# Kernel tuning notes

Hardware: AMD Instinct MI355X
Metric: run time of the kernel (lower is better)

The kernel has to match this reference:

```python
import math
import numpy as np
import jax
import jax.numpy as jnp
from jax import lax

D_MODEL = 1024
BATCH = 8
SEQ = 4096
DEPTH = 2

CTX_LEN = 256
GRID_W = 64
N_EVEN = (DEPTH + 1) // 2
N_ODD = DEPTH // 2
N_MOD = 9
D_FF = 2816
EPS = 1e-6

DA_HEADS = 4
DA_HD = 64
DA_VD = 2 * DA_HD
ML_HEADS = 4
ML_QK = 64
ML_V = 128
ML_CONV = 3
GLA_HEADS = 4
GLA_K = 128
GLA_V = 256
GLA_RANK = 16
GLA_TAU = 16.0

CHUNK = 64
Q_BLOCK = 128
ROPE_BASE = 10000.0
ROPE_AXIS = DA_HD // 2

EVEN_SPLITS = (DA_HEADS * 2 * DA_HD, DA_HEADS * 2 * DA_HD, DA_HEADS * DA_VD,
               2 * ML_HEADS * ML_QK, ML_HEADS * ML_V, ML_HEADS * ML_V, 4 * ML_HEADS)
EVEN_IN = sum(EVEN_SPLITS)
ODD_SPLITS = (GLA_HEADS * GLA_K, GLA_HEADS * GLA_K, GLA_HEADS * GLA_V, GLA_HEADS * GLA_V, 2 * GLA_RANK)
ODD_IN = sum(ODD_SPLITS)


def _split(p, sizes):
    idx = np.cumsum(sizes)[:-1].tolist()
    return jnp.split(p, idx, axis=-1)


def rms_norm(x, g):
    xf = x.astype(jnp.float32)
    y = xf * lax.rsqrt(jnp.mean(xf * xf, axis=-1, keepdims=True) + EPS)
    return y.astype(x.dtype) * g


def ada_norm(x, g, shift, scale):
    return rms_norm(x, g) * (1.0 + scale) + shift


def swiglu(h, w_in, w_out):
    a, b = jnp.split(h @ w_in, 2, axis=-1)
    return (jax.nn.silu(a) * b) @ w_out


def axial_rope_tables(rows, dtype):
    row = jnp.repeat(jnp.arange(rows), GRID_W).astype(jnp.float32)
    col = (jnp.arange(rows * GRID_W) % GRID_W).astype(jnp.float32)
    inv = ROPE_BASE ** (-jnp.arange(ROPE_AXIS // 2, dtype=jnp.float32) * 2.0 / ROPE_AXIS)
    ar = row[:, None] * inv
    ac = col[:, None] * inv
    return (jnp.cos(ar).astype(dtype), jnp.sin(ar).astype(dtype),
            jnp.cos(ac).astype(dtype), jnp.sin(ac).astype(dtype))


def _rope_1d(x, cos, sin):
    cos = cos[None, :, None, None, :]
    sin = sin[None, :, None, None, :]
    x1, x2 = jnp.split(x, 2, axis=-1)
    return jnp.concatenate([x1 * cos - x2 * sin, x2 * cos + x1 * sin], axis=-1)


def rope_2d(x, rope):
    cr, sr, cc, sc = rope
    xr, xc = jnp.split(x, 2, axis=-1)
    return jnp.concatenate([_rope_1d(xr, cr, sr), _rope_1d(xc, cc, sc)], axis=-1)


def diff_softmax_core(q, k, v, lam):
    s = jnp.einsum('bqhcd,bkhcd->bhcqk', q.astype(jnp.float32), k.astype(jnp.float32)) * (DA_HD ** -0.5)
    p = jax.nn.softmax(s, axis=-1)
    w = p[:, :, 0] - lam * p[:, :, 1]
    return jnp.einsum('bhqk,bkhe->bqhe', w, v.astype(jnp.float32))


def diff_attn_latent(q, k, v, lam):
    b, t, h, _, d = q.shape
    nb = t // Q_BLOCK
    qb = jnp.moveaxis(q.reshape(b, nb, Q_BLOCK, h, 2, d), 1, 0)
    out = lax.map(lambda qq: diff_softmax_core(qq, k, v, lam), qb)
    return jnp.moveaxis(out, 0, 1).reshape(b, t, h, -1)


def dw_conv(x, w, bias):
    ch = x.shape[-1]
    pad = ML_CONV // 2
    y = lax.conv_general_dilated(x, w[:, None, :].astype(x.dtype), window_strides=(1,),
                                 padding=((pad, pad),), dimension_numbers=('NWC', 'WIO', 'NWC'),
                                 feature_group_count=ch)
    return y + bias


def to_chunks(a):
    b, s, h = a.shape[:3]
    rest = a.shape[3:]
    a = a.reshape((b, s // CHUNK, CHUNK, h) + rest)
    return a.transpose((1, 0, 3, 2) + tuple(range(4, a.ndim)))


def from_chunks(y):
    nc, b, h, l = y.shape[:4]
    rest = y.shape[4:]
    y = y.transpose((1, 0, 3, 2) + tuple(range(4, y.ndim)))
    return y.reshape((b, nc * l, h) + rest)


def mlstm_scan(q, k, v, ig, lf, state):
    xs = tuple(to_chunks(a.astype(jnp.float32)) for a in (q, k, v, ig, lf))
    tril = jnp.tril(jnp.ones((CHUNK, CHUNK), dtype=bool))

    def step(carry, inp):
        cmat, nvec, m = carry
        qc, kc, vc, ic, fc = inp
        bcum = jnp.cumsum(fc, axis=-1)
        dmat = jnp.where(tril, bcum[..., :, None] - bcum[..., None, :] + ic[..., None, :], -jnp.inf)
        m_inter = bcum + m[..., None]
        m_t = jnp.maximum(m_inter, jnp.max(dmat, axis=-1))
        w_inter = jnp.exp(m_inter - m_t)
        s = jnp.einsum('bhtd,bhsd->bhts', qc, kc) * jnp.exp(dmat - m_t[..., None])
        num = jnp.einsum('bhts,bhse->bhte', s, vc) + w_inter[..., None] * jnp.einsum('bhtd,bhed->bhte', qc, cmat)
        den = jnp.sum(s, axis=-1) + w_inter * jnp.einsum('bhtd,bhd->bht', qc, nvec)
        h = num / jnp.maximum(jnp.abs(den), jnp.exp(-m_t))[..., None]
        bl = bcum[..., -1]
        g = bl[..., None] - bcum + ic
        m_new = jnp.maximum(bl + m, jnp.max(g, axis=-1))
        decay = jnp.exp(bl + m - m_new)
        wk = jnp.exp(g - m_new[..., None])
        cmat = decay[..., None, None] * cmat + jnp.einsum('bhs,bhse,bhsd->bhed', wk, vc, kc)
        nvec = decay[..., None] * nvec + jnp.einsum('bhs,bhsd->bhd', wk, kc)
        return (cmat, nvec, m_new), h

    state, hs = lax.scan(step, state, xs)
    return from_chunks(hs), state


def gla_scan(q, k, v, la, state):
    xs = tuple(to_chunks(a.astype(jnp.float32)) for a in (q, k, v, la))
    tril = jnp.tril(jnp.ones((CHUNK, CHUNK), dtype=bool))

    def step(smat, inp):
        qc, kc, vc, ac = inp
        bcum = jnp.cumsum(ac, axis=2)
        qe = qc * jnp.exp(bcum)
        ke = kc * jnp.exp(-bcum)
        a = jnp.where(tril, jnp.einsum('bhtd,bhsd->bhts', qe, ke), 0.0)
        o = jnp.einsum('bhts,bhse->bhte', a, vc) + jnp.einsum('bhtd,bhde->bhte', qe, smat)
        bl = bcum[:, :, -1]
        kd = kc * jnp.exp(bl[:, :, None] - bcum)
        smat = jnp.exp(bl)[..., None] * smat + jnp.einsum('bhsd,bhse->bhde', kd, vc)
        return smat, o

    state, os_ = lax.scan(step, state, xs)
    return from_chunks(os_), state


def bidir_scan(scan, qkv_c, qkv_x, gc_f, gc_b, gx_f, gx_b, st0, need_ctx):
    def rev(arrs):
        return tuple(jnp.flip(a, axis=1) for a in arrs)
    yc_f, s_f = scan(*qkv_c, *gc_f, st0)
    yc_b, s_b = scan(*rev(qkv_c), *rev(gc_b), st0)
    yx_f, _ = scan(*qkv_x, *gx_f, s_f)
    yx_b, _ = scan(*rev(qkv_x), *rev(gx_b), s_b)
    yx = yx_f + jnp.flip(yx_b, axis=1)
    yc = yc_f + jnp.flip(yc_b, axis=1) if need_ctx else None
    return yx, yc


def even_mixer(hx, hc, w_in, w_out, diff_lambda, diff_norm_g, conv_w, conv_b, gate_b, ml_norm_g,
               lam_init, rope, need_ctx):
    dt = hx.dtype
    px = _split(hx @ w_in, EVEN_SPLITS)
    pc = _split(hc @ w_in, EVEN_SPLITS)
    lp = diff_lambda.astype(jnp.float32)
    lam = jnp.exp(jnp.sum(lp[0] * lp[1])) - jnp.exp(jnp.sum(lp[2] * lp[3])) + lam_init

    def da_heads(p):
        b, t = p[0].shape[:2]
        return (p[0].reshape(b, t, DA_HEADS, 2, DA_HD), p[1].reshape(b, t, DA_HEADS, 2, DA_HD),
                p[2].reshape(b, t, DA_HEADS, DA_VD))

    def ml_heads(p):
        b, t = p[0].shape[:2]
        qk = jax.nn.silu(dw_conv(p[3], conv_w, conv_b))
        q, k = jnp.split(qk, 2, axis=-1)
        q = q.reshape(b, t, ML_HEADS, ML_QK) * (ML_QK ** -0.5)
        k = k.reshape(b, t, ML_HEADS, ML_QK)
        v = p[4].reshape(b, t, ML_HEADS, ML_V)
        g = (p[6] + gate_b.reshape(-1)).astype(jnp.float32).reshape(b, t, 4, ML_HEADS)
        fwd = (g[:, :, 0], jax.nn.log_sigmoid(g[:, :, 2]))
        bwd = (g[:, :, 1], jax.nn.log_sigmoid(g[:, :, 3]))
        return (q, k, v), fwd, bwd

    def merge(attn, mem, o_pre):
        b, t = attn.shape[:2]
        a = (rms_norm(attn, diff_norm_g) * (1.0 - lam_init)).reshape(b, t, -1)
        m = rms_norm(mem, ml_norm_g).reshape(b, t, -1) * jax.nn.sigmoid(o_pre)
        return jnp.concatenate([a, m], axis=-1).astype(dt) @ w_out

    qx, kx, vx = da_heads(px)
    qc, kc, vc = da_heads(pc)
    qx = rope_2d(qx, rope)
    kx = rope_2d(kx, rope)
    ax = diff_attn_latent(qx, jnp.concatenate([kc, kx], axis=1), jnp.concatenate([vc, vx], axis=1), lam)

    qkv_x, gx_f, gx_b = ml_heads(px)
    qkv_c, gc_f, gc_b = ml_heads(pc)
    bsz = hx.shape[0]
    st0 = (jnp.zeros((bsz, ML_HEADS, ML_V, ML_QK), jnp.float32),
           jnp.zeros((bsz, ML_HEADS, ML_QK), jnp.float32),
           jnp.zeros((bsz, ML_HEADS), jnp.float32))
    mx, mc = bidir_scan(mlstm_scan, qkv_c, qkv_x, gc_f, gc_b, gx_f, gx_b, st0, need_ctx)

    out_x = merge(ax, mx, px[5])
    out_c = merge(diff_softmax_core(qc, kc, vc, lam), mc, pc[5]) if need_ctx else None
    return out_x, out_c


def odd_mixer(hx, hc, w_in, w_out, w_gate, b_gate, norm_g, need_ctx):
    dt = hx.dtype
    px = _split(hx @ w_in, ODD_SPLITS)
    pc = _split(hc @ w_in, ODD_SPLITS)

    def heads(p):
        b, t = p[0].shape[:2]
        q = p[0].reshape(b, t, GLA_HEADS, GLA_K) * (GLA_K ** -0.5)
        k = p[1].reshape(b, t, GLA_HEADS, GLA_K)
        v = p[2].reshape(b, t, GLA_HEADS, GLA_V)
        lr_f, lr_b = jnp.split(p[4], 2, axis=-1)

        def decay(lr, d):
            z = (lr @ w_gate[d] + b_gate[d]).astype(jnp.float32)
            return (jax.nn.log_sigmoid(z) / GLA_TAU).reshape(b, t, GLA_HEADS, GLA_K)
        return (q, k, v), (decay(lr_f, 0),), (decay(lr_b, 1),)

    def merge(o, r):
        b, t = o.shape[:2]
        y = rms_norm(o, norm_g).reshape(b, t, -1) * jax.nn.silu(r)
        return y.astype(dt) @ w_out

    qkv_x, gx_f, gx_b = heads(px)
    qkv_c, gc_f, gc_b = heads(pc)
    st0 = jnp.zeros((hx.shape[0], GLA_HEADS, GLA_K, GLA_V), jnp.float32)
    ox, oc = bidir_scan(gla_scan, qkv_c, qkv_x, gc_f, gc_b, gx_f, gx_b, st0, need_ctx)
    out_x = merge(ox, px[3])
    out_c = merge(oc, pc[3]) if need_ctx else None
    return out_x, out_c


def setup_inputs(seed: int = 0) -> dict:
    key = jax.random.key(seed)
    ks = iter(jax.random.split(key, 32))

    def nrm(shape, scale):
        return jax.random.normal(next(ks), shape, jnp.float32) * scale

# ... rest of the reference not shown
```

## Files before the change

kernel.hip:

```cpp
#include <hip/hip_runtime.h>
#include <hip/hip_cooperative_groups.h>
#include <cstdio>
#include <type_traits>
namespace cg = cooperative_groups;

#ifndef ONE_LAUNCH
#define ONE_LAUNCH 1
#endif

#define DI __device__ __forceinline__
#define LAS __attribute__((address_space(3)))
typedef unsigned short bf16_t;
typedef short bf16x8 __attribute__((ext_vector_type(8)));
typedef short s16x4 __attribute__((ext_vector_type(4)));
typedef float f32x4 __attribute__((ext_vector_type(4)));
typedef unsigned u32x4 __attribute__((ext_vector_type(4)));
typedef unsigned u32x2 __attribute__((ext_vector_type(2)));

constexpr int D = 1024, NB = 8, SEQ = 4096, CTXL = 256;
constexpr int TCTX = NB * CTXL;
constexpr int TLAT = NB * SEQ;
constexpr int T = TCTX + TLAT;
constexpr int DFF = 2816, NFF = 5632;
constexpr int PN = 3328;
constexpr int PLD = 3104;
constexpr int NMOD = 9 * D;
constexpr float EPS = 1e-6f;
constexpr int NTHREADS = 512;
constexpr int LDS_BYTES = 147456;

constexpr size_t WS_CTL = 0;
constexpr size_t WS_MODS = 16384;
constexpr size_t WS_GATES = WS_MODS + (size_t)2 * 9 * NMOD * 4;
constexpr size_t WS_XC = WS_GATES + (size_t)T * 16 * 4;
constexpr size_t WS_WFI = WS_XC + (size_t)TCTX * D * 4;
constexpr size_t SZ_WFI = (size_t)NFF * D * 2;
constexpr size_t WS_WFO = WS_WFI + 4 * SZ_WFI;
constexpr size_t SZ_WFO = (size_t)D * DFF * 2;
constexpr size_t WS_WMI = WS_WFO + 4 * SZ_WFO;
constexpr size_t SZ_WMI = (size_t)PN * D * 2;
constexpr size_t WS_WMO = WS_WMI + 2 * SZ_WMI;
constexpr size_t SZ_WMO = (size_t)D * D * 2;
constexpr size_t WS_HB = WS_WMO + 2 * SZ_WMO;
constexpr size_t WS_PH = WS_HB + (size_t)T * D * 2;
constexpr size_t WS_SC = WS_PH + (size_t)T * PLD * 2;
constexpr size_t WS_ROPE = WS_SC + (size_t)T * D * 2 * 2;
constexpr size_t WS_END = WS_ROPE + 8192;

struct Params {
    const float *x, *c, *ctx, *c_ctx, *ada_w, *ada_b, *norm_g, *ffn_w_in, *ffn_w_out, *even_w_in, *even_w_out, *diff_lambda, *diff_norm_g,
        *conv_w, *conv_b, *gate_b, *ml_norm_g, *odd_w_in, *odd_w_out, *gla_w_gate, *gla_b_gate, *gla_norm_g, *final_g;
    float* out;
    unsigned char* ws;
    int ph_lo, ph_hi, coop, pad;
};

DI int tid_op() { int t = threadIdx.x; asm volatile("" : "+v"(t)); return t; }
DI int bid_op() { int b = blockIdx.x; asm volatile("" : "+s"(b)); return b; }
DI bf16_t f2bf(float f) { unsigned u = __float_as_uint(f); u += 0x7fffu + ((u >> 16) & 1u); return (bf16_t)(u >> 16); }
DI float bf2f(bf16_t b) { return __uint_as_float(((unsigned)b) << 16); }
typedef __bf16 hbf2 __attribute__((ext_vector_type(2)));
typedef float f32x2 __attribute__((ext_vector_type(2)));
DI unsigned pack2(float lo, float hi) { const f32x2 v = {lo, hi}; const hbf2 r = __builtin_convertvector(v, hbf2); return __builtin_bit_cast(unsigned, r); }
DI float siluf(float a) { return a * __builtin_amdgcn_rcpf(1.f + __expf(-a)); }
DI float sigmoidf(float a) { return __builtin_amdgcn_rcpf(1.f + __expf(-a)); }
DI float logsigf(float x) { return fminf(x, 0.f) - __logf(1.f + __expf(-fabsf(x))); }
DI void lds_barrier() { asm volatile("s_waitcnt lgkmcnt(0)" ::: "memory"); __builtin_amdgcn_s_barrier(); asm volatile("" ::: "memory"); }
DI f32x4 mfma16(bf16x8 a, bf16x8 b, f32x4 c) { return __builtin_amdgcn_mfma_f32_16x16x32_bf16(a, b, c, 0, 0, 0); }
DI bf16x8 ldfrag(const bf16_t* base, int ld, int row, int k0) { return *(const bf16x8*)(base + row * ld + k0); }
DI float wave_sum(float v) { for (int o = 32; o > 0; o >>= 1) v += __shfl_xor(v, o); return v; }
DI float wave_max(float v) { for (int o = 32; o > 0; o >>= 1) v = fmaxf(v, __shfl_xor(v, o)); return v; }
DI const float* xrow_src(const float* sc, const float* sl, int row) { return row < TCTX ? sc + (size_t)row * D : sl + (size_t)(row - TCTX) * D; }
DI float* xrow_dst(float* sc, float* sl, int row) { return row < TCTX ? sc + (size_t)row * D : sl + (size_t)(row - TCTX) * D; }
DI int mod_row(int row) { return row < TCTX ? 8 : (row - TCTX) >> 12; }

namespace g8 {
constexpr int BM = 256, BK = 64, HALF = 128, HTB = HALF * BK * 2, NXCD = 8, WGM = 8;
DI int lds_byte(int r, int c) { const int st = (r >> 4) * 2 + (c >> 5), rr = r & 15, cc = c & 31, ob = rr * 64 + cc * 2; return st * 1024 + (ob ^ (((ob >> 9) & 1) << 5)); }
DI void stage_rc(int b, int& R, int& C) { const int st = b / 1024, sb = b % 1024, swz = sb ^ (((sb >> 9) & 1) << 5); R = (st >> 1) * 16 + swz / 64; C = (st & 1) * 32 + (swz % 64) / 2; }
DI int perm32(int rho) { const int n = rho >> 4, i = rho & 15; return 8 * (i >> 2) + 4 * n + (i & 3); }
struct Unit { int pm, pn; };
struct Gemm { const bf16_t* A; const bf16_t* Bt; int M, N, K, ld; };
struct SingleUnit { Unit u; DI bool next(int i, Unit& o) const { if (i != 0) return false; o = u; return true; } };
struct StaticOrder {
    int nM, nN, nwg, G, c;
    DI void init(int M, int N, int G_, int c_) { nM = M / BM; nN = N / BM; nwg = nM * nN; G = G_; c = c_; }
    DI bool next(int i, Unit& u) const {
        const long L = (long)i * G + c; if (L >= nwg) return false;
        int wgid = (int)L; { const int q = nwg / NXCD, r = nwg % NXCD, xcd = wgid % NXCD, off = wgid / NXCD; wgid = (xcd < r ? xcd * (q + 1) : r * (q + 1) + (xcd - r) * q) + off; }
        const int nig = WGM * nN, gid = wgid / nig, fm = gid * WGM, gsz = (nM - fm) < WGM ? (nM - fm) : WGM;
        u.pm = fm + ((wgid % nig) % gsz); u.pn = (wgid % nig) / gsz; return true;
    }
};

template <class Epi, class Sched>
DI void gemm_phase(LAS unsigned char* lds, const Gemm g, const Sched& S, const Epi& E) {
    const int tid = tid_op(), wid = __builtin_amdgcn_readfirstlane(tid >> 6), lane = tid & 63, wr = wid >> 2, wc = wid & 3, fr = lane & 15, fq = lane >> 4;
    const int K = g.K, nt = K / BK, LD = g.ld;
    unsigned voffA[2], voffB[2];
#pragma unroll
    for (int i = 0; i < 2; ++i) { int R, C; stage_rc(tid * 16 + i * 8192, R, C); const int Rb = Epi::PERM ? ((R & ~31) + perm32(R & 31)) : R;
        voffA[i] = (unsigned)(R * LD + C) * 2u; voffB[i] = (unsigned)(Rb * LD + C) * 2u; }
    const size_t kstep = (size_t)(BK * 2);
    const size_t hstep = (size_t)HALF * LD * 2;
    const size_t tstep = 2 * hstep;
    const unsigned ldsw = (unsigned)wid * 1024u;
    const int aoff = lds_byte(wr * 64 + fr, fq * 8), boff = lds_byte(wc * 32 + fr, fq * 8);
#define G8_SA(b, h) (((b) * 2 + (h)) * HTB)
#define G8_SB(b, h) ((4 + (b) * 2 + (h)) * HTB)
#define G8_STAGE(bufoff, gbase, voff) do { _Pragma("unroll") for (int _i = 0; _i < 2; ++_i) \
        __builtin_amdgcn_global_load_lds((const unsigned*)((const char*)(gbase) + (voff)[_i]), (LAS unsigned*)(lds + (bufoff) + ldsw + _i * 8192), 16, 0, 0); } while (0)
#define G8_LDA(dst, b, h) do { _Pragma("unroll") for (int m = 0; m < 4; ++m) _Pragma("unroll") for (int k = 0; k < 2; ++k) dst[m][k] = *(const LAS bf16x8*)(lds + G8_SA(b, h) + aoff + m * 2048 + k * 1024); } while (0)
#define G8_LDB(dst, b, h) do { _Pragma("unroll") for (int n = 0; n < 2; ++n) _Pragma("unroll") for (int k = 0; k < 2; ++k) dst[n][k] = *(const LAS bf16x8*)(lds + G8_SB(b, h) + boff + n * 2048 + k * 1024); } while (0)
#define G8_MMA(ai, bj, At, Bt) do { __builtin_amdgcn_s_setprio(1); _Pragma("unroll") for (int m = 0; m < 4; ++m) _Pragma("unroll") for (int n = 0; n < 2; ++n) _Pragma("unroll") for (int k = 0; k < 2; ++k) \
        acc[ai][bj][m][n] = __builtin_amdgcn_mfma_f32_16x16x32_bf16(Bt[n][k], At[m][k], acc[ai][bj][m][n], 0, 0, 0); __builtin_amdgcn_s_setprio(0); } while (0)
#define G8_WAIT_V(n) asm volatile("s_waitcnt vmcnt(" #n ")" ::: "memory")
#define G8_WAIT_L(n) asm volatile("s_waitcnt lgkmcnt(" #n ")" ::: "memory")
#define G8_BAR __builtin_amdgcn_s_barrier()
#define G8_SCHED __builtin_amdgcn_sched_barrier(0)
    Unit cur, nxt; int ui = 0;
    if (!S.next(0, cur)) return;
    f32x4 acc[2][2][4][2];
#pragma unroll
    for (int a = 0; a < 2; ++a)
#pragma unroll
        for (int b = 0; b < 2; ++b)
#pragma unroll
            for (int m = 0; m < 4; ++m)
#pragma unroll
                for (int n = 0; n < 2; ++n) acc[a][b][m][n] = (f32x4){0.f, 0.f, 0.f, 0.f};
    bf16x8 At[4][2], B0[2][2], B1[2][2];
    const char* cA = (const char*)g.A + (size_t)cur.pm * tstep; const char* cB = (const char*)g.Bt + (size_t)cur.pn * tstep;
    G8_STAGE(G8_SB(0, 0), cB, voffB); G8_STAGE(G8_SA(0, 0), cA, voffA); G8_STAGE(G8_SB(0, 1), cB + hstep, voffB); G8_STAGE(G8_SA(0, 1), cA + hstep, voffA);
    if (wr == 1) G8_BAR;
    G8_WAIT_V(4); G8_BAR;
    G8_STAGE(G8_SB(1, 0), cB + kstep, voffB); G8_STAGE(G8_SA(1, 0), cA + kstep, voffA); G8_STAGE(G8_SB(1, 1), cB + hstep + kstep, voffB);
    G8_WAIT_V(6); G8_BAR;
    for (;;) {
        const bool has_next = S.next(ui + 1, nxt);
        const char* nA = has_next ? (const char*)g.A + (size_t)nxt.pm * tstep : cA; const char* nB = has_next ? (const char*)g.Bt + (size_t)nxt.pn * tstep : cB;
        for (int t = 0; t < nt; t += 2) {
            const bool last = (t == nt - 2);
            const char* a1 = cA + (size_t)(t + 1) * kstep;
            const char* a2 = last ? nA : cA + (size_t)(t + 2) * kstep; const char* b2 = last ? nB : cB + (size_t)(t + 2) * kstep;
            const char* a3 = a2 + kstep; const char* b3 = b2 + kstep;
            G8_LDB(B0, 0, 0); G8_SCHED; G8_LDA(At, 0, 0); G8_STAGE(G8_SA(1, 1), a1 + hstep, voffA);
            G8_WAIT_L(8); G8_BAR; G8_WAIT_L(0); G8_MMA(0, 0, At, B0); G8_BAR; G8_SCHED;
            G8_LDB(B1, 0, 1); G8_STAGE(G8_SB(0, 0), b2, voffB);
            G8_BAR; G8_WAIT_L(0); G8_MMA(0, 1, At, B1); G8_BAR;
            G8_LDA(At, 0, 1); G8_STAGE(G8_SA(0, 0), a2, voffA);
            G8_BAR; G8_WAIT_L(0); G8_MMA(1, 0, At, B0); G8_BAR; G8_SCHED;
            G8_STAGE(G8_SB(0, 1), b2 + hstep, voffB);
            G8_WAIT_V(6); G8_BAR; G8_MMA(1, 1, At, B1); G8_BAR;
            G8_LDB(B0, 1, 0); G8_SCHED; G8_LDA(At, 1, 0); G8_STAGE(G8_SA(0, 1), a2 + hstep, voffA);
            G8_WAIT_L(8); G8_BAR; G8_WAIT_L(0); G8_MMA(0, 0, At, B0); G8_BAR; G8_SCHED;
            G8_LDB(B1, 1, 1); G8_STAGE(G8_SB(1, 0), b3, voffB);
            G8_BAR; G8_WAIT_L(0); G8_MMA(0, 1, At, B1); G8_BAR;
            G8_LDA(At, 1, 1); G8_STAGE(G8_SA(1, 0), a3, voffA);
            G8_BAR; G8_WAIT_L(0); G8_MMA(1, 0, At, B0); G8_BAR; G8_SCHED;
            G8_STAGE(G8_SB(1, 1), b3 + hstep, voffB);
            G8_WAIT_V(6); G8_BAR; G8_MMA(1, 1, At, B1); G8_BAR;
        }
        E(acc, cur, wr, wc, fr, fq);
        if (!has_next) break;
#pragma unroll
        for (int a = 0; a < 2; ++a)
#pragma unroll
            for (int b = 0; b < 2; ++b)
#pragma unroll
                for (int m = 0; m < 4; ++m)
#pragma unroll
                    for (int n = 0; n < 2; ++n) acc[a][b][m][n] = (f32x4){0.f, 0.f, 0.f, 0.f};
        cur = nxt; cA = nA; cB = nB; ++ui;
    }
    G8_WAIT_V(0);
    if (wr == 0) G8_BAR;
    G8_BAR;
#undef G8_SA
#undef G8_SB
#undef G8_STAGE
#undef G8_LDA
#undef G8_LDB
#undef G8_MMA
#undef G8_WAIT_V
#undef G8_WAIT_L
#undef G8_BAR
#undef G8_SCHED
}

struct EpiSwiglu {
    static constexpr bool PERM = true;
    bf16_t* H; int row_base;
    DI void operator()(const f32x4 (&acc)[2][2][4][2], const Unit& u, int wr, int wc, int fr, int fq) const {
        const int row0 = row_base + u.pm * BM + wr * 64 + fr, col0 = u.pn * 128 + wc * 32 + 8 * fq;
#pragma unroll
        for (int ai = 0; ai < 2; ++ai)
#pragma unroll
            for (int m = 0; m < 4; ++m) {
                bf16_t* rowp = H + (size_t)(row0 + ai * HALF + m * 16) * DFF + col0;
                const f32x4 a0 = acc[ai][0][m][0], a1 = acc[ai][0][m][1], b0 = acc[ai][1][m][0], b1 = acc[ai][1][m][1];
                u32x4 o;
                o[0] = pack2(siluf(a0[0]) * b0[0], siluf(a0[1]) * b0[1]); o[1] = pack2(siluf(a0[2]) * b0[2], siluf(a0[3]) * b0[3]);
                o[2] = pack2(siluf(a1[0]) * b1[0], siluf(a1[1]) * b1[1]); o[3] = pack2(siluf(a1[2]) * b1[2], siluf(a1[3]) * b1[3]);
                *(u32x4*)rowp = o;
            }
    }
};
struct EpiResid {
    static constexpr bool PERM = false;
    const float* src_ctx; const float* src_lat; float* dst_ctx; float* dst_lat; const float* mods; int gate_idx; float coef; int row_base;
    DI void operator()(const f32x4 (&acc)[2][2][4][2], const Unit& u, int wr, int wc, int fr, int fq) const {
        const int trow = row_base + u.pm * BM;
        const float* gate = mods + (size_t)mod_row(trow) * NMOD + gate_idx * D;
        const float* Sp = xrow_src(src_ctx, src_lat, trow); float* Dp = xrow_dst(dst_ctx, dst_lat, trow);
        const int r0 = wr * 64 + fr, col0 = u.pn * BM + wc * 32 + 4 * fq;
        auto& A = const_cast<f32x4 (&)[2][2][4][2]>(acc);
        {
            f32x4 gv[2][2];
            __builtin_amdgcn_sched_barrier(0);
#pragma unroll
            for (int bj = 0; bj < 2; ++bj)
#pragma unroll
                for (int n = 0; n < 2; ++n) gv[bj][n] = *(const f32x4*)(gate + col0 + bj * HALF + n * 16);
            __builtin_amdgcn_sched_barrier(0);
#pragma unroll
            for (int bj = 0; bj < 2; ++bj)
#pragma unroll
                for (int n = 0; n < 2; ++n) {
                    const f32x4 gvv = gv[bj][n] * coef;
#pragma unroll
                    for (int ai = 0; ai < 2; ++ai)
#pragma unroll
                        for (int m = 0; m < 4; ++m) { A[ai][bj][m][n] *= gvv; asm volatile("" : "+v"(A[ai][bj][m][n])); }
                }
        }
        auto batch = [&](auto MM, int ai, int m0) {
            constexpr int NM = decltype(MM)::value;
            f32x4 xv[NM][2][2];
            __builtin_amdgcn_sched_barrier(0);
#pragma unroll
            for (int mm = 0; mm < NM; ++mm)
#pragma unroll
                for (int bj = 0; bj < 2; ++bj)
#pragma unroll
                    for (int n = 0; n < 2; ++n) xv[mm][bj][n] = *(const f32x4*)(Sp + (size_t)(r0 + ai * HALF + (m0 + mm) * 16) * D + col0 + bj * HALF + n * 16);
            __builtin_amdgcn_sched_barrier(0);
            asm volatile("s_waitcnt vmcnt(0)" ::: "memory");
            __builtin_amdgcn_sched_barrier(0);
#pragma unroll
            for (int mm = 0; mm < NM; ++mm)
#pragma unroll
                for (int bj = 0; bj < 2; ++bj)
#pragma unroll
                    for (int n = 0; n < 2; ++n) *(f32x4*)(Dp + (size_t)(r0 + ai * HALF + (m0 + mm) * 16) * D + col0 + bj * HALF + n * 16) = xv[mm][bj][n] + A[ai][bj][m0 + mm][n];
            asm volatile("" ::: "memory");
        };
        __builtin_amdgcn_sched_barrier(0);
        batch(std::integral_constant<int, 2>{}, 0, 0); batch(std::integral_constant<int, 2>{}, 0, 2);
        batch(std::integral_constant<int, 2>{}, 1, 0); batch(std::integral_constant<int, 2>{}, 1, 2);
    }
};
struct EpiPartial {
    static constexpr bool PERM = false;
    bf16_t* slab; const float* gate; float coef;
    DI void operator()(const f32x4 (&acc)[2][2][4][2], const Unit& u, int wr, int wc, int fr, int fq) const {
        const int r0 = u.pm * BM + wr * 64 + fr, col0 = u.pn * BM + wc * 32 + 4 * fq;
#pragma unroll
        for (int bj = 0; bj < 2; ++bj)
#pragma unroll
            for (int n = 0; n < 2; ++n) {
                const f32x4 gv = *(const f32x4*)(gate + col0 + bj * HALF + n * 16) * coef;
#pragma unroll
                for (int ai = 0; ai < 2; ++ai)
#pragma unroll
                    for (int m = 0; m < 4; ++m) {
                        const f32x4 v = gv * acc[ai][bj][m][n];
                        u32x2 o; o[0] = pack2(v[0], v[1]); o[1] = pack2(v[2], v[3]);
                        *(u32x2*)(slab + (size_t)(r0 + ai * HALF + m * 16) * D + col0 + bj * HALF + n * 16) = o;
                    }
            }
    }
};
struct EpiP {
    static constexpr bool PERM = true;
    bf16_t* P; float* gates; const float* gate_b;
    DI void operator()(const f32x4 (&acc)[2][2][4][2], const Unit& u, int wr, int wc, int fr, int fq) const {
        const int row0 = u.pm * BM + wr * 64 + fr;
#pragma unroll
        for (int bj = 0; bj < 2; ++bj) {
            const int col0 = u.pn * BM + bj * HALF + wc * 32 + 8 * fq;
            if (col0 >= PLD) continue;
            const bool isg = gates != nullptr && col0 >= 3072 && col0 < 3088;
#pragma unroll
            for (int ai = 0; ai < 2; ++ai)
#pragma unroll
                for (int m = 0; m < 4; ++m) {
                    const int row = row0 + ai * HALF + m * 16;
                    const f32x4 v0 = acc[ai][bj][m][0], v1 = acc[ai][bj][m][1];
                    u32x4 o; o[0] = pack2(v0[0], v0[1]); o[1] = pack2(v0[2], v0[3]); o[2] = pack2(v1[0], v1[1]); o[3] = pack2(v1[2], v1[3]);
                    *(u32x4*)(P + (size_t)row * PLD + col0) = o;
                    if (isg) {
                        const int gc = col0 - 3072;
                        float* gp = gates + (size_t)row * 16 + gc;
                        const f32x4 b0 = *(const f32x4*)(gate_b + gc), b1 = *(const f32x4*)(gate_b + gc + 4);
                        *(f32x4*)gp = v0 + b0; *(f32x4*)(gp + 4) = v1 + b1;
                    }
                }
        }
    }
};
}

struct TrJob { const float* src; bf16_t* dst; int K, Nsrc, Nvalid, mode, tk, tn; };
DI void tr_load(const TrJob& j, f32x4 (&r)[8]) {
    const int tid = tid_op(), n = j.tn * 256 + (tid & 63) * 4, k0 = j.tk * 64;
    const int sc = j.mode == 1 ? ((n >> 7) & 1) * DFF + (n >> 8) * 128 + (n & 127) : n;
#pragma unroll
    for (int it = 0; it < 8; ++it) { const int kk = it * 8 + (tid >> 6); r[it] = (n < j.Nvalid) ? *(const f32x4*)(j.src + (size_t)(k0 + kk) * j.Nsrc + sc) : (f32x4){0.f, 0.f, 0.f, 0.f}; }
}
DI void tr_store(const TrJob& j, const f32x4 (&r)[8], float* tile) {
    const int tid = tid_op(), n0 = j.tn * 256, k0 = j.tk * 64;
#pragma unroll
    for (int it = 0; it < 8; ++it) {
        float* tp = tile + (it * 8 + (tid >> 6)) * 257 + (tid & 63) * 4;
        tp[0] = r[it][0]; tp[1] = r[it][1]; tp[2] = r[it][2]; tp[3] = r[it][3];
    }
    __syncthreads();
    {
        const int g = tid & 7;
#pragma unroll
        for (int it = 0; it < 4; ++it) {
            const int rr = it * 64 + (tid >> 3);
            const float* tp = tile + (8 * g) * 257 + rr;
            u32x4 o;
            o[0] = pack2(tp[0], tp[257]); o[1] = pack2(tp[2 * 257], tp[3 * 257]); o[2] = pack2(tp[4 * 257], tp[5 * 257]); o[3] = pack2(tp[6 * 257], tp[7 * 257]);
            *(u32x4*)(j.dst + (size_t)(n0 + rr) * j.K + k0 + 8 * g) = o;
        }
    }
    __syncthreads();
}

DI void phase_prep(const Params& p, unsigned char* smem) {
    const int tid = tid_op(), bid = bid_op(), nblk = gridDim.x;
    if (bid == 0) { float* rt = (float*)(p.ws + WS_ROPE);
        for (int i = tid; i < 1024; i += NTHREADS) { const int pos = i >> 4, f = i & 15; float sn, cs; sincosf((float)pos * powf(10000.0f, -(float)f * (2.0f / 32.0f)), &sn, &cs); rt[2 * i] = cs; rt[2 * i + 1] = sn; } }
    { const f32x4* src = (const f32x4*)p.ctx; f32x4* dst = (f32x4*)(p.ws + WS_XC);
      for (int i = bid * NTHREADS + tid; i < TCTX * D / 4; i += nblk * NTHREADS) dst[i] = src[i]; }
    float* tile = (float*)smem;
    constexpr int N_FI = 16 * 22, N_FO = 44 * 4, N_MI = 16 * 13, N_MO = 16 * 4;
    constexpr int E_FI = 4 * N_FI, E_FO = E_FI + 4 * N_FO, E_MI = E_FO + 2 * N_MI, E_MO = E_MI + 2 * N_MO;
    auto decode = [&](int it) -> TrJob {
        TrJob j;
        if (it < E_FI) { const int q = it / N_FI, t = it % N_FI; j = TrJob{p.ffn_w_in + (size_t)q * D * NFF, (bf16_t*)(p.ws + WS_WFI + q * SZ_WFI), D, NFF, NFF, 1, t % 16, t / 16}; }
        else if (it < E_FO) { const int i2 = it - E_FI, q = i2 / N_FO, t = i2 % N_FO; j = TrJob{p.ffn_w_out + (size_t)q * DFF * D, (bf16_t*)(p.ws + WS_WFO + q * SZ_WFO), DFF, D, D, 0, t % 44, t / 44}; }
        else if (it < E_MI) { const int i2 = it - E_FO, q = i2 / N_MI, t = i2 % N_MI; j = TrJob{q == 0 ? p.even_w_in : p.odd_w_in, (bf16_t*)(p.ws + WS_WMI + q * SZ_WMI), D, q == 0 ? 3088 : 3104, q == 0 ? 3088 : 3104, 0, t % 16, t / 16}; }
        else { const int i2 = it - E_MI, q = i2 / N_MO, t = i2 % N_MO; j = TrJob{q == 0 ? p.even_w_out : p.odd_w_out, (bf16_t*)(p.ws + WS_WMO + q * SZ_WMO), D, D, D, 0, t % 16, t / 16}; }
        return j;
    };
    {
        f32x4 r0[8], r1[8], r2[8];
        int it = bid;
        if (it < E_MO) { TrJob j = decode(it); tr_load(j, r0); }
        if (it + nblk < E_MO) { TrJob j = decode(it + nblk); tr_load(j, r1); }
        for (;;) {
            if (it >= E_MO) break;
            if (it + 2 * nblk < E_MO) { TrJob jn = decode(it + 2 * nblk); tr_load(jn, r2); }
            { TrJob j = decode(it); tr_store(j, r0, tile); } it += nblk;
            if (it >= E_MO) break;
            if (it + 2 * nblk < E_MO) { TrJob jn = decode(it + 2 * nblk); tr_load(jn, r0); }
            { TrJob j = decode(it); tr_store(j, r1, tile); } it += nblk;
            if (it >= E_MO) break;
            if (it + 2 * nblk < E_MO) { TrJob jn = decode(it + 2 * nblk); tr_load(jn, r1); }
            { TrJob j = decode(it); tr_store(j, r2, tile); } it += nblk;
        }
    }
    float* sv = (float*)smem;
    f32x4* red = (f32x4*)(smem + 9 * D * 4);
    bool staged = false;
    for (int ch = bid; ch < 256; ch += nblk) {
        if (!staged) {
            __syncthreads();
            for (int i = tid; i < 9 * D; i += NTHREADS) { const float v = i < 8 * D ? p.c[i] : p.c_ctx[i - 8 * D]; sv[i] = siluf(v); }
            __syncthreads(); staged = true;
        }
        const int l = ch >> 7, j0 = (ch & 127) * 72, cg = tid % 18, kg = tid / 18;
        if (kg < 28) {
            f32x4 a[9];
#pragma unroll
            for (int r = 0; r < 9; ++r) a[r] = (f32x4){0.f, 0.f, 0.f, 0.f};
            const float* w = p.ada_w + (size_t)l * D * NMOD + j0 + 4 * cg;
            const int k1 = (kg + 1) * 37 < D ? (kg + 1) * 37 : D;
#pragma unroll 4
            for (int k = kg * 37; k < k1; ++k) {
                const f32x4 wv = *(const f32x4*)(w + (size_t)k * NMOD);
#pragma unroll
                for (int r = 0; r < 9; ++r) a[r] += wv * sv[r * D + k];
            }
#pragma unroll
            for (int r = 0; r < 9; ++r) red[(kg * 9 + r) * 18 + cg] = a[r];
        }
        __syncthreads();
        if (tid < 162) {
            const int r = tid / 18, cc = tid % 18; f32x4 sacc = (f32x4){0.f, 0.f, 0.f, 0.f};
            for (int g = 0; g < 28; ++g) sacc += red[(g * 9 + r) * 18 + cc];
            *(f32x4*)((float*)(p.ws + WS_MODS) + ((size_t)l * 9 + r) * NMOD + j0 + 4 * cc) = sacc + *(const f32x4*)(p.ada_b + (size_t)l * NMOD + j0 + 4 * cc);
        }
        __syncthreads();
    }
}

DI void phase_norm(const float* src_ctx, const float* src_lat, bf16_t* HB, const float* mods_l, const float* g, int kshift, int row_lo, const bf16_t* slab, int nsl, float* xc_out) {
    const int tid = tid_op(); const int lane = tid & 63, gw = bid_op() * 8 + (tid >> 6), nw = gridDim.x * 8;
    for (int row = row_lo + gw; row < T; row += nw) {
        const float* xr = xrow_src(src_ctx, src_lat, row);
        const float* md = mods_l + (size_t)mod_row(row) * NMOD;
        f32x4 v[4]; float ss = 0.f;
#pragma unroll
        for (int i = 0; i < 4; ++i) {
            v[i] = *(const f32x4*)(xr + i * 256 + lane * 4);
            if (slab != nullptr && row < TCTX) {
                for (int sl = 0; sl < nsl; ++sl) { const u32x2 q = *(const u32x2*)(slab + ((size_t)sl * TCTX + row) * D + i * 256 + lane * 4);
                    v[i][0] += bf2f((bf16_t)(q[0] & 0xffffu)); v[i][1] += bf2f((bf16_t)(q[0] >> 16)); v[i][2] += bf2f((bf16_t)(q[1] & 0xffffu)); v[i][3] += bf2f((bf16_t)(q[1] >> 16)); }
                *(f32x4*)(xc_out + (size_t)row * D + i * 256 + lane * 4) = v[i];
            }
            ss += v[i][0] * v[i][0] + v[i][1] * v[i][1] + v[i][2] * v[i][2] + v[i][3] * v[i][3];
        }
        ss = wave_sum(ss);
        const float rstd = rsqrtf(ss * (1.f / D) + EPS);
#pragma unroll
        for (int i = 0; i < 4; ++i) {
            const int cidx = i * 256 + lane * 4;
            const f32x4 gg = *(const f32x4*)(g + cidx), sh = *(const f32x4*)(md + kshift * D + cidx), sc = *(const f32x4*)(md + (kshift + 1) * D + cidx);
            const f32x4 h = v[i] * rstd * gg * (sc + 1.f) + sh;
            u32x2 o; o[0] = pack2(h[0], h[1]); o[1] = pack2(h[2], h[3]);
            *(u32x2*)(HB + (size_t)row * D + cidx) = o;
        }
    }
}

DI void phase_final(float* X, const float* g) {
    const int tid = tid_op(); const int lane = tid & 63, gw = bid_op() * 8 + (tid >> 6), nw = gridDim.x * 8;
    for (int row = gw; row < TLAT; row += nw) {
        float* xr = X + (size_t)row * D;
        f32x4 v[4]; float ss = 0.f;
#pragma unroll
        for (int i = 0; i < 4; ++i) { v[i] = *(const f32x4*)(xr + i * 256 + lane * 4); ss += v[i][0] * v[i][0] + v[i][1] * v[i][1] + v[i][2] * v[i][2] + v[i][3] * v[i][3]; }
        ss = wave_sum(ss);
        const float rstd = rsqrtf(ss * (1.f / D) + EPS);
#pragma unroll
        for (int i = 0; i < 4; ++i) { const int cidx = i * 256 + lane * 4; *(f32x4*)(xr + cidx) = v[i] * rstd * *(const f32x4*)(g + cidx); }
    }
}

DI void phase_e0(const Params& p, unsigned char* smem) {
    const int tid = tid_op();
    bf16_t* P = (bf16_t*)(p.ws + WS_PH);
    bf16_t* QKC = (bf16_t*)(p.ws + WS_SC);
    float* tab = (float*)smem;
    for (int i = tid; i < 1024; i += NTHREADS) {
        const int pos = i >> 4, f = i & 15;
        const float inv = powf(10000.0f, -(float)f * (2.0f / 32.0f));
        const float ang = (float)pos * inv;
        float s, c; sincosf(ang, &s, &c);
        tab[2 * i] = c; tab[2 * i + 1] = s;
    }
    __syncthreads();
    const int rsub = tid >> 6, t64 = tid & 63;
    const int ch0 = t64 * 8;
    float w0[8], w1[8], w2[8], cb[8];
#pragma unroll
    for (int j = 0; j < 8; ++j) { w0[j] = p.conv_w[ch0 + j]; w1[j] = p.conv_w[512 + ch0 + j]; w2[j] = p.conv_w[1024 + ch0 + j]; cb[j] = p.conv_b[ch0 + j]; }
    const float qs = ch0 < 256 ? 0.125f : 1.0f;
    const int grp = t64 >> 1, half = t64 & 1;
    const int cA = grp * 32 + half * 8;
    const int which = grp >> 4, axis = grp & 1;
    const float sc = which == 0 ? 0.18033688011112042f : 1.0f;
    for (int chunk = bid_op(); chunk < T / 8; chunk += gridDim.x) {
        const int row0 = chunk * 8;
        const bool isctx = row0 < TCTX;
        const int seq0 = isctx ? (row0 & 255) : ((row0 - TCTX) & 4095);
        const int seqlen = isctx ? CTXL : SEQ;
        {
            const int i = rsub, row = row0 + i, t = seq0 + i;
            {
                const bf16_t* src = P + (size_t)row * PLD + 1536 + ch0;
                const u32x4 z = (u32x4){0u, 0u, 0u, 0u};
                const u32x4 xm = t > 0 ? *(const u32x4*)(src - PLD) : z;
                const u32x4 x0 = *(const u32x4*)src;
                const u32x4 xp = t + 1 < seqlen ? *(const u32x4*)(src + PLD) : z;
                u32x4 o;
#pragma unroll
                for (int j = 0; j < 4; ++j) {
                    const float y0 = w0[2 * j] * bf2f((bf16_t)(xm[j] & 0xffffu)) + w1[2 * j] * bf2f((bf16_t)(x0[j] & 0xffffu)) + w2[2 * j] * bf2f((bf16_t)(xp[j] & 0xffffu)) + cb[2 * j];
                    const float y1 = w0[2 * j + 1] * bf2f((bf16_t)(xm[j] >> 16)) + w1[2 * j + 1] * bf2f((bf16_t)(x0[j] >> 16)) + w2[2 * j + 1] * bf2f((bf16_t)(xp[j] >> 16)) + cb[2 * j + 1];
                    o[j] = pack2(siluf(y0) * qs, siluf(y1) * qs);
                }
                *(u32x4*)(QKC + (size_t)row * 512 + ch0) = o;
            }
            if (!isctx && which == 1) {
                bf16_t* r = P + (size_t)row * PLD + cA;
                const u32x4 a = *(const u32x4*)r, b = *(const u32x4*)(r + 16);
                const int pos = axis == 0 ? (t >> 6) : (t & 63);
                u32x4 oa, ob;
#pragma unroll
                for (int j = 0; j < 4; ++j) {
                    float a0 = bf2f((bf16_t)(a[j] & 0xffffu)), a1 = bf2f((bf16_t)(a[j] >> 16)), b0 = bf2f((bf16_t)(b[j] & 0xffffu)), b1 = bf2f((bf16_t)(b[j] >> 16));
                    if (!isctx) {
                        const int f0 = half * 8 + 2 * j;
                        const float c0 = tab[2 * (pos * 16 + f0)], s0 = tab[2 * (pos * 16 + f0) + 1], c1 = tab[2 * (pos * 16 + f0 + 1)], s1 = tab[2 * (pos * 16 + f0 + 1) + 1];
                        const float na0 = a0 * c0 - b0 * s0, nb0 = b0 * c0 + a0 * s0, na1 = a1 * c1 - b1 * s1, nb1 = b1 * c1 + a1 * s1;
                        a0 = na0; b0 = nb0; a1 = na1; b1 = nb1;
                    }
                    oa[j] = pack2(a0 * sc, a1 * sc); ob[j] = pack2(b0 * sc, b1 * sc);
                }
                *(u32x4*)r = oa; *(u32x4*)(r + 16) = ob;
            }
        }
    }
}

DI void attn_item(const Params& p, int item, unsigned char* smem, float lam) {
    const int tid = tid_op(), wid = tid >> 6, lane = tid & 63, fr = lane & 15, fq = lane >> 4;
    const bf16_t* P = (const bf16_t*)(p.ws + WS_PH);
    bf16_t* HB = (bf16_t*)(p.ws + WS_HB);
    constexpr int KLD = 136, VLD = 144, BUF = 64 * KLD + 64 * VLD;
    bf16_t* L0 = (bf16_t*)smem;
    int b, h, qrow0, nkt; bool isctx = item >= 1024;
    if (!isctx) { b = item >> 7; h = (item >> 5) & 3; const int qb = item & 31; qrow0 = TCTX + b * SEQ + qb * 128; nkt = 68; }
    else { const int it = item - 1024; b = it >> 3; h = (it >> 1) & 3; const int qb = it & 1; qrow0 = b * CTXL + qb * 128; nkt = 4; }
    const int qrow = qrow0 + wid * 16 + fr;
    bf16x8 Qf[2][2];
    {
        const int tq = (qrow - TCTX) & 4095;
        const float qsc = 0.18033688011112042f;
#pragma unroll
        for (int c = 0; c < 2; ++c)
#pragma unroll
            for (int ks = 0; ks < 2; ++ks) {
                const u32x4 raw = *(const u32x4*)(P + (size_t)qrow * PLD + h * 128 + c * 64 + ks * 32 + 8 * fq);
                u32x4 outw;
#pragma unroll
                for (int w2 = 0; w2 < 4; ++w2) {
                    const unsigned mine = raw[w2], other = (unsigned)__shfl_xor((int)raw[w2], 32);
                    float m0 = bf2f((bf16_t)(mine & 0xffffu)), m1 = bf2f((bf16_t)(mine >> 16));
                    if (!isctx) {
                        const float o0 = bf2f((bf16_t)(other & 0xffffu)), o1 = bf2f((bf16_t)(other >> 16));
                        const int fi = 8 * (fq & 1) + 2 * w2;
                        const int pos = ks == 0 ? (tq >> 6) : (tq & 63);
                        const f32x4 cs4 = *(const f32x4*)((const float*)(p.ws + WS_ROPE) + 2 * (pos * 16 + fi));
                        const float c0 = cs4[0], s0 = cs4[1], c1 = cs4[2], s1 = cs4[3];
                        m0 = fq < 2 ? m0 * c0 - o0 * s0 : m0 * c0 + o0 * s0;
                        m1 = fq < 2 ? m1 * c1 - o1 * s1 : m1 * c1 + o1 * s1;
                    }
                    outw[w2] = pack2(m0 * qsc, m1 * qsc);
                }
                Qf[c][ks] = __builtin_bit_cast(bf16x8, outw);
            }
    }
    f32x4 O[2][8];
#pragma unroll
    for (int c = 0; c < 2; ++c)
#pragma unroll
        for (int e = 0; e < 8; ++e) O[c][e] = (f32x4){0.f, 0.f, 0.f, 0.f};
    float mrun[2] = {-1e30f, -1e30f};
    f32x4 Lacc[2] = {(f32x4){0.f, 0.f, 0.f, 0.f}, (f32x4){0.f, 0.f, 0.f, 0.f}};
    const bf16x8 ones = (bf16x8){0x3F80, 0x3F80, 0x3F80, 0x3F80, 0x3F80, 0x3F80, 0x3F80, 0x3F80};
    const int skey[2] = {tid >> 4, (tid >> 4) + 32}; const int sc8 = (tid & 15) * 8;
    u32x4 kreg[2], vreg[2];
    auto krow = [&](int kt, int key) -> size_t { return (size_t)(kt < 4 ? b * CTXL + kt * 64 + key : TCTX + b * SEQ + (kt - 4) * 64 + key); };
    auto prefetch = [&](int kt) {
#pragma unroll
        for (int i = 0; i < 2; ++i) {
            const bf16_t* rp = P + krow(kt, skey[i]) * PLD + h * 128 + sc8;
            kreg[i] = *(const u32x4*)(rp + 512);
            vreg[i] = *(const u32x4*)(rp + 1024);
        }
    };
    auto stage = [&](int buf) {
        bf16_t* Kb = L0 + buf * BUF; bf16_t* Vb = Kb + 64 * KLD;
#pragma unroll
        for (int i = 0; i < 2; ++i) { *(u32x4*)(Kb + skey[i] * KLD + sc8) = kreg[i]; *(u32x4*)(Vb + skey[i] * VLD + sc8) = vreg[i]; }
    };
    prefetch(0); stage(0);
    if (nkt > 1) prefetch(1);
    lds_barrier();
    for (int kt = 0; kt < nkt; ++kt) {
        if (kt + 1 < nkt) stage((kt + 1) & 1);
        if (kt + 2 < nkt) prefetch(kt + 2);
        const bf16_t* Ks = L0 + (kt & 1) * BUF; const bf16_t* Vs = Ks + 64 * KLD;
        bf16x8 pf[2][2];
#pragma unroll
        for (int c = 0; c < 2; ++c) {
            f32x4 s[4];
#pragma unroll
            for (int sub = 0; sub < 4; ++sub) {
                s[sub] = (f32x4){0.f, 0.f, 0.f, 0.f};
#pragma unroll
                for (int ks = 0; ks < 2; ++ks) s[sub] = mfma16(ldfrag(Ks, KLD, sub * 16 + fr, c * 64 + ks * 32 + 8 * fq), Qf[c][ks], s[sub]);
            }
            float mx = fmaxf(fmaxf(s[0][0], s[0][1]), fmaxf(s[0][2], s[0][3]));
#pragma unroll
            for (int sub = 1; sub < 4; ++sub) mx = fmaxf(mx, fmaxf(fmaxf(s[sub][0], s[sub][1]), fmaxf(s[sub][2], s[sub][3])));
            mx = fmaxf(mx, __shfl_xor(mx, 16)); mx = fmaxf(mx, __shfl_xor(mx, 32));
            if (__builtin_amdgcn_ballot_w64(mx > mrun[c] + 8.0f) != 0ull) {
                const float mnew = fmaxf(mrun[c], mx), alpha = __builtin_amdgcn_exp2f(mrun[c] - mnew);
                mrun[c] = mnew; Lacc[c] *= alpha;
#pragma unroll
                for (int e = 0; e < 8; ++e) O[c][e] *= alpha;
            }
            const float mref = mrun[c];
#pragma unroll
            for (int sub = 0; sub < 4; ++sub)
#pragma unroll
                for (int j = 0; j < 4; ++j) s[sub][j] = __builtin_amdgcn_exp2f(s[sub][j] - mref);
#pragma unroll
            for (int s2 = 0; s2 < 2; ++s2) {
                u32x4 pk;
                pk[0] = pack2(s[2 * s2][0], s[2 * s2][1]); pk[1] = pack2(s[2 * s2][2], s[2 * s2][3]);
                pk[2] = pack2(s[2 * s2 + 1][0], s[2 * s2 + 1][1]); pk[3] = pack2(s[2 * s2 + 1][2], s[2 * s2 + 1][3]);
                pf[c][s2] = __builtin_bit_cast(bf16x8, pk);
            }
        }
        const int voff = (4 * fq + (fr >> 2)) * VLD + 4 * (fr & 3);
#pragma unroll
        for (int e = 0; e < 8; ++e)
#pragma unroll
            for (int s2 = 0; s2 < 2; ++s2) {
                const s16x4 lo = __builtin_amdgcn_ds_read_tr16_b64_v4i16((LAS s16x4*)(LAS unsigned char*)(unsigned char*)(Vs + voff + (32 * s2) * VLD + 16 * e));
                const s16x4 hi = __builtin_amdgcn_ds_read_tr16_b64_v4i16((LAS s16x4*)(LAS unsigned char*)(unsigned char*)(Vs + voff + (32 * s2 + 16) * VLD + 16 * e));
                const bf16x8 vf = __builtin_shufflevector(lo, hi, 0, 1, 2, 3, 4, 5, 6, 7);
                O[0][e] = mfma16(vf, pf[0][s2], O[0][e]);
                O[1][e] = mfma16(vf, pf[1][s2], O[1][e]);
            }
#pragma unroll
        for (int s2 = 0; s2 < 2; ++s2) { Lacc[0] = mfma16(ones, pf[0][s2], Lacc[0]); Lacc[1] = mfma16(ones, pf[1][s2], Lacc[1]); }
        lds_barrier();
    }
    const float i0 = 1.f / Lacc[0][0], i1 = lam / Lacc[1][0];
    float ss = 0.f;
#pragma unroll
    for (int e = 0; e < 8; ++e)
#pragma unroll
        for (int j = 0; j < 4; ++j) { const float v = O[0][e][j] * i0 - O[1][e][j] * i1; O[0][e][j] = v; ss += v * v; }
    ss += __shfl_xor(ss, 16); ss += __shfl_xor(ss, 32);
    const float rstd = rsqrtf(ss * (1.f / 128.f) + EPS) * 0.8f;
#pragma unroll
    for (int e = 0; e < 8; ++e) {
        const f32x4 g = *(const f32x4*)(p.diff_norm_g + e * 16 + 4 * fq);
        u32x2 o; o[0] = pack2(O[0][e][0] * rstd * g[0], O[0][e][1] * rstd * g[1]); o[1] = pack2(O[0][e][2] * rstd * g[2], O[0][e][3] * rstd * g[3]);
        *(u32x2*)(HB + (size_t)qrow * D + h * 128 + e * 16 + 4 * fq) = o;
    }
}

DI void mlstm_scan(const Params& p, int sb, unsigned char* smem) {
    const int tid = tid_op(), wid = tid >> 6, lane = tid & 63, fr = lane & 15, fq = lane >> 4;
    const int b = sb >> 3, h = (sb >> 1) & 3, dir = sb & 1;
    const bf16_t* P = (const bf16_t*)(p.ws + WS_PH);
    const bf16_t* QKC = (const bf16_t*)(p.ws + WS_SC);
    bf16_t* MO = (bf16_t*)(p.ws + WS_SC) + (size_t)(1 + dir) * T * 512;
    const float* GT = (const float*)(p.ws + WS_GATES);
    bf16_t* Qs = (bf16_t*)smem; bf16_t* Ks = Qs + 64 * 72; bf16_t* KwT = Ks + 64 * 72; bf16_t* VT = KwT + 64 * 72  ; bf16_t* Sw = VT + 64 * 136; bf16_t* Cb = Sw + 64 * 72;
    float* fa = (float*)(Cb + 2 * 128 * 72);
    float* s_bc = fa; float* s_ic = fa + 64; float* s_mt = fa + 128; float* s_wi = fa + 192; float* s_wk = fa + 256; float* s_nv = fa + 320; float* s_qn = fa + 384; float* s_rsp = fa + 448;   float* s_sc = fa + 704;
    for (int i = tid; i < 2 * 128 * 72; i += NTHREADS) Cb[i] = 0;
    if (tid < 64) s_nv[tid] = 0.f;
    f32x4 Cacc[4] = {(f32x4){0.f, 0.f, 0.f, 0.f}, (f32x4){0.f, 0.f, 0.f, 0.f}, (f32x4){0.f, 0.f, 0.f, 0.f}, (f32x4){0.f, 0.f, 0.f, 0.f}};
    float mstate = 0.f;
    const int tr = wid >> 1, tc0 = (wid & 1) * 2;
    auto chunk_row0 = [&](int ci) -> int { return ci < 4 ? b * CTXL + (dir ? 3 - ci : ci) * 64 : TCTX + b * SEQ + (dir ? 63 - (ci - 4) : ci - 4) * 64; };
    auto pos_row = [&](int r0, int i) -> int { return r0 + (dir ? 63 - i : i); };
    u32x4 qreg, kreg, vreg[2]; float gi = 0.f, gf = 0.f;
    const int vrow[2] = {tid >> 4, (tid >> 4) + 32}; const int vcol = (tid & 15) * 8;
    const int qi = tid >> 3, qc8 = (tid & 7) * 8;
    auto prefetch = [&](int ci) {
        const int r0 = chunk_row0(ci);
        qreg = *(const u32x4*)(QKC + (size_t)pos_row(r0, qi) * 512 + h * 64 + qc8);
        kreg = *(const u32x4*)(QKC + (size_t)pos_row(r0, qi) * 512 + 256 + h * 64 + qc8);
        vreg[0] = *(const u32x4*)(P + (size_t)pos_row(r0, vrow[0]) * PLD + 2048 + h * 128 + vcol); vreg[1] = *(const u32x4*)(P + (size_t)pos_row(r0, vrow[1]) * PLD + 2048 + h * 128 + vcol);
        if (tid < 64) { const float* g = GT + (size_t)pos_row(r0, tid) * 16; gi = g[dir * 4 + h]; gf = g[(2 + dir) * 4 + h]; }
    };
    prefetch(0);
    int cur = 0;
    for (int ci = 0; ci < 68; ++ci) {
        const int r0 = chunk_row0(ci);
        lds_barrier();
        *(u32x4*)(Qs + qi * 72 + qc8) = qreg;
        *(u32x4*)(Ks + qi * 72 + qc8) = kreg;
        *(u32x4*)(VT + vrow[0] * 136 + vcol) = vreg[0]; *(u32x4*)(VT + vrow[1] * 136 + vcol) = vreg[1];
        if (wid == 0) {
            const float f = logsigf(gf);
            float bc = f;
            for (int o = 1; o < 64; o <<= 1) { const float t = __shfl_up(bc, o); if (lane >= o) bc += t; }
            const float bl = __shfl(bc, 63);
            float pm = gi - bc;
            for (int o = 1; o < 64; o <<= 1) { const float t = __shfl_up(pm, o); if (lane >= o) pm = fmaxf(pm, t); }
            const float mt = bc + fmaxf(mstate, pm);
            const float wi = __expf(bc + mstate - mt);
            const float g = bl - bc + gi;
            const float gmax = wave_max(g);
            const float mnew = fmaxf(bl + mstate, gmax);
            const float wk = __expf(g - mnew);
            const float decay = __expf(bl + mstate - mnew);
            s_bc[lane] = bc; s_ic[lane] = gi; s_mt[lane] = mt; s_wi[lane] = wi; s_wk[lane] = wk;
            if (lane == 0) s_sc[0] = decay;
            mstate = mnew;
        }
        lds_barrier();
        if (ci + 1 < 68) prefetch(ci + 1);
        {
            const int s = tid & 63, d8 = (tid >> 6) * 8; const float wk = s_wk[s];
            const int sslot = 32 * (s >> 5) + 8 * ((s >> 2) & 3) + 4 * ((s >> 4) & 1) + (s & 3);
// ... 532 lines not shown
```

Baseline: 4.819 ms.

## Move query RoPE and scaling into the prep pass; widen prep rows per chunk

Query RoPE rotation and softmax scaling move out of the attention item and into the conv/RoPE prep pass, which now rotates queries in place (context queries get the scale only). Attention then loads Q fragments directly, with no shuffles or table lookups. The prep loop handles 16 rows per chunk with all loads issued up front, so more memory traffic is in flight. The global RoPE table in the workspace is removed, at the cost of extra prep work and more registers held for the batched loads.

```diff
diff --git a/kernel.hip b/kernel.hip
--- a/kernel.hip
+++ b/kernel.hip
@@ -44,8 +44,7 @@
 constexpr size_t WS_HB = WS_WMO + 2 * SZ_WMO;
 constexpr size_t WS_PH = WS_HB + (size_t)T * D * 2;
 constexpr size_t WS_SC = WS_PH + (size_t)T * PLD * 2;
-constexpr size_t WS_ROPE = WS_SC + (size_t)T * D * 2 * 2;
-constexpr size_t WS_END = WS_ROPE + 8192;
+constexpr size_t WS_END = WS_SC + (size_t)T * D * 2 * 2;
 
 struct Params {
     const float *x, *c, *ctx, *c_ctx, *ada_w, *ada_b, *norm_g, *ffn_w_in, *ffn_w_out, *even_w_in, *even_w_out, *diff_lambda, *diff_norm_g,
@@ -342,8 +341,6 @@
 
 DI void phase_prep(const Params& p, unsigned char* smem) {
     const int tid = tid_op(), bid = bid_op(), nblk = gridDim.x;
-    if (bid == 0) { float* rt = (float*)(p.ws + WS_ROPE);
-        for (int i = tid; i < 1024; i += NTHREADS) { const int pos = i >> 4, f = i & 15; float sn, cs; sincosf((float)pos * powf(10000.0f, -(float)f * (2.0f / 32.0f)), &sn, &cs); rt[2 * i] = cs; rt[2 * i + 1] = sn; } }
     { const f32x4* src = (const f32x4*)p.ctx; f32x4* dst = (f32x4*)(p.ws + WS_XC);
       for (int i = bid * NTHREADS + tid; i < TCTX * D / 4; i += nblk * NTHREADS) dst[i] = src[i]; }
     float* tile = (float*)smem;
@@ -475,31 +472,41 @@
     const int cA = grp * 32 + half * 8;
     const int which = grp >> 4, axis = grp & 1;
     const float sc = which == 0 ? 0.18033688011112042f : 1.0f;
-    for (int chunk = bid_op(); chunk < T / 8; chunk += gridDim.x) {
-        const int row0 = chunk * 8;
+    for (int chunk = bid_op(); chunk < T / 16; chunk += gridDim.x) {
+        const int row0 = chunk * 16;
         const bool isctx = row0 < TCTX;
         const int seq0 = isctx ? (row0 & 255) : ((row0 - TCTX) & 4095);
         const int seqlen = isctx ? CTXL : SEQ;
-        {
-            const int i = rsub, row = row0 + i, t = seq0 + i;
+        u32x4 xm[2], x0[2], xp[2], ra[2], rb[2];
+#pragma unroll
+        for (int hh = 0; hh < 2; ++hh) {
+            const int i = rsub + 8 * hh, row = row0 + i, t = seq0 + i;
+            const bf16_t* src = P + (size_t)row * PLD + 1536 + ch0;
+            xm[hh] = *(const u32x4*)(src - (t > 0 ? PLD : 0));
+            x0[hh] = *(const u32x4*)src;
+            xp[hh] = *(const u32x4*)(src + (t + 1 < seqlen ? PLD : 0));
+            const bf16_t* r = P + (size_t)row * PLD + cA;
+            ra[hh] = *(const u32x4*)r; rb[hh] = *(const u32x4*)(r + 16);
+        }
+        asm volatile("" ::: "memory");
+#pragma unroll
+        for (int hh = 0; hh < 2; ++hh) {
+            const int i = rsub + 8 * hh, row = row0 + i, t = seq0 + i;
             {
-                const bf16_t* src = P + (size_t)row * PLD + 1536 + ch0;
-                const u32x4 z = (u32x4){0u, 0u, 0u, 0u};
-                const u32x4 xm = t > 0 ? *(const u32x4*)(src - PLD) : z;
-                const u32x4 x0 = *(const u32x4*)src;
-                const u32x4 xp = t + 1 < seqlen ? *(const u32x4*)(src + PLD) : z;
+                const bool hm = t > 0, hp = t + 1 < seqlen;
                 u32x4 o;
 #pragma unroll
                 for (int j = 0; j < 4; ++j) {
-                    const float y0 = w0[2 * j] * bf2f((bf16_t)(xm[j] & 0xffffu)) + w1[2 * j] * bf2f((bf16_t)(x0[j] & 0xffffu)) + w2[2 * j] * bf2f((bf16_t)(xp[j] & 0xffffu)) + cb[2 * j];
-                    const float y1 = w0[2 * j + 1] * bf2f((bf16_t)(xm[j] >> 16)) + w1[2 * j + 1] * bf2f((bf16_t)(x0[j] >> 16)) + w2[2 * j + 1] * bf2f((bf16_t)(xp[j] >> 16)) + cb[2 * j + 1];
+                    const unsigned m_ = hm ? xm[hh][j] : 0u, p_ = hp ? xp[hh][j] : 0u, c_ = x0[hh][j];
+                    const float y0 = w0[2 * j] * bf2f((bf16_t)(m_ & 0xffffu)) + w1[2 * j] * bf2f((bf16_t)(c_ & 0xffffu)) + w2[2 * j] * bf2f((bf16_t)(p_ & 0xffffu)) + cb[2 * j];
+                    const float y1 = w0[2 * j + 1] * bf2f((bf16_t)(m_ >> 16)) + w1[2 * j + 1] * bf2f((bf16_t)(c_ >> 16)) + w2[2 * j + 1] * bf2f((bf16_t)(p_ >> 16)) + cb[2 * j + 1];
                     o[j] = pack2(siluf(y0) * qs, siluf(y1) * qs);
                 }
                 *(u32x4*)(QKC + (size_t)row * 512 + ch0) = o;
             }
-            if (!isctx && which == 1) {
+            if (!isctx || which == 0) {
                 bf16_t* r = P + (size_t)row * PLD + cA;
-                const u32x4 a = *(const u32x4*)r, b = *(const u32x4*)(r + 16);
+                const u32x4 a = ra[hh], b = rb[hh];
                 const int pos = axis == 0 ? (t >> 6) : (t & 63);
                 u32x4 oa, ob;
 #pragma unroll
@@ -530,33 +537,10 @@
     else { const int it = item - 1024; b = it >> 3; h = (it >> 1) & 3; const int qb = it & 1; qrow0 = b * CTXL + qb * 128; nkt = 4; }
     const int qrow = qrow0 + wid * 16 + fr;
     bf16x8 Qf[2][2];
-    {
-        const int tq = (qrow - TCTX) & 4095;
-        const float qsc = 0.18033688011112042f;
-#pragma unroll
-        for (int c = 0; c < 2; ++c)
-#pragma unroll
-            for (int ks = 0; ks < 2; ++ks) {
-                const u32x4 raw = *(const u32x4*)(P + (size_t)qrow * PLD + h * 128 + c * 64 + ks * 32 + 8 * fq);
-                u32x4 outw;
-#pragma unroll
-                for (int w2 = 0; w2 < 4; ++w2) {
-                    const unsigned mine = raw[w2], other = (unsigned)__shfl_xor((int)raw[w2], 32);
-                    float m0 = bf2f((bf16_t)(mine & 0xffffu)), m1 = bf2f((bf16_t)(mine >> 16));
-                    if (!isctx) {
-                        const float o0 = bf2f((bf16_t)(other & 0xffffu)), o1 = bf2f((bf16_t)(other >> 16));
-                        const int fi = 8 * (fq & 1) + 2 * w2;
-                        const int pos = ks == 0 ? (tq >> 6) : (tq & 63);
-                        const f32x4 cs4 = *(const f32x4*)((const float*)(p.ws + WS_ROPE) + 2 * (pos * 16 + fi));
-                        const float c0 = cs4[0], s0 = cs4[1], c1 = cs4[2], s1 = cs4[3];
-                        m0 = fq < 2 ? m0 * c0 - o0 * s0 : m0 * c0 + o0 * s0;
-                        m1 = fq < 2 ? m1 * c1 - o1 * s1 : m1 * c1 + o1 * s1;
-                    }
-                    outw[w2] = pack2(m0 * qsc, m1 * qsc);
-                }
-                Qf[c][ks] = __builtin_bit_cast(bf16x8, outw);
-            }
-    }
+#pragma unroll
+    for (int c = 0; c < 2; ++c)
+#pragma unroll
+        for (int ks = 0; ks < 2; ++ks) Qf[c][ks] = *(const bf16x8*)(P + (size_t)qrow * PLD + h * 128 + c * 64 + ks * 32 + 8 * fq);
     f32x4 O[2][8];
 #pragma unroll
     for (int c = 0; c < 2; ++c)
```

New measurement: 4.783 ms. Within noise of the previous version (-0.7%).
